# Kernel optimization log

Hardware: AMD Instinct MI355X
Metric: run time of the kernel (lower is better)

Reference implementation:

```python
import jax
import jax.numpy as jnp
from jax import lax
import numpy as np


D_MODEL = 4096
BATCH = 1
SEQ = 8192
DEPTH = 1

CHUNK = 64
Q_BLOCK = 128
EPS = 1e-6
D_MIX = D_MODEL
LRU_WIDTH = D_MIX // 2
LRU_BLOCKS = 16
LRU_BLOCK_DIM = LRU_WIDTH // LRU_BLOCKS
CONV_WIDTH = 4
LRU_C = 8.0
MLA_HEADS = 16
QK_NOPE_DIM = 128
QK_ROPE_DIM = 64
QK_HEAD_DIM = QK_NOPE_DIM + QK_ROPE_DIM
V_HEAD_DIM = (D_MIX - LRU_WIDTH) // MLA_HEADS
Q_LORA_RANK = 1024
KV_LORA_RANK = 512
ROPE_THETA = 10000.0
D_FF = ((8 * D_MODEL // 3 + 255) // 256) * 256
IN_SPLITS = (LRU_WIDTH, LRU_WIDTH, Q_LORA_RANK, KV_LORA_RANK, QK_ROPE_DIM)
IN_COLS = sum(IN_SPLITS)
N_MOD = 6


def rms_norm(x, g):
    xf = x.astype(jnp.float32)
    y = xf * lax.rsqrt(jnp.mean(xf * xf, axis=-1, keepdims=True) + EPS)
    return (y * g.astype(jnp.float32)).astype(x.dtype)


def split_cols(t, sizes):
    offs = np.cumsum(sizes)[:-1].tolist()
    return jnp.split(t, offs, axis=-1)


def causal_depthwise_conv(x, w, b):
    S = x.shape[1]
    xp = jnp.pad(x, ((0, 0), (CONV_WIDTH - 1, 0), (0, 0)))
    y = b
    for k in range(CONV_WIDTH):
        y = y + xp[:, k:k + S, :] * w[k]
    return y


def block_diag_linear(x, w, b):
    B, S, _ = x.shape
    xb = x.reshape(B, S, LRU_BLOCKS, LRU_BLOCK_DIM)
    return jnp.einsum('bsni,nij->bsnj', xb, w).reshape(B, S, LRU_WIDTH) + b


def rg_lru(x, w_a, b_a, w_x, b_x, lam):
    r = jax.nn.sigmoid(block_diag_linear(x, w_a, b_a).astype(jnp.float32))
    i = jax.nn.sigmoid(block_diag_linear(x, w_x, b_x).astype(jnp.float32))
    log_a = -LRU_C * r * jax.nn.softplus(-lam.astype(jnp.float32))
    a = jnp.exp(log_a)
    u = jnp.sqrt(-jnp.expm1(2.0 * log_a)) * (i * x.astype(jnp.float32))

    def combine(left, right):
        a1, b1 = left
        a2, b2 = right
        return a1 * a2, a2 * b1 + b2

    _, h = lax.associative_scan(combine, (a, u), axis=1)
    return h.astype(x.dtype)


def rope_angles(positions):
    inv_freq = ROPE_THETA ** (-jnp.arange(0, QK_ROPE_DIM, 2, dtype=jnp.float32) / QK_ROPE_DIM)
    ang = positions.astype(jnp.float32)[..., None] * inv_freq
    return jnp.cos(ang), jnp.sin(ang)


def apply_rope(x, cos, sin):
    xf = x.astype(jnp.float32)
    x1, x2 = jnp.split(xf, 2, axis=-1)
    return jnp.concatenate([x1 * cos - x2 * sin, x2 * cos + x1 * sin], axis=-1).astype(x.dtype)


def mla(q_lat, kv_lat, k_rope, positions, g_q, w_q_up, g_kv, w_kv_up):
    B, S, _ = q_lat.shape
    q = jnp.dot(rms_norm(q_lat, g_q), w_q_up).reshape(B, S, MLA_HEADS, QK_HEAD_DIM)
    q_nope, q_pe = q[..., :QK_NOPE_DIM], q[..., QK_NOPE_DIM:]
    kv = jnp.dot(rms_norm(kv_lat, g_kv), w_kv_up).reshape(B, S, MLA_HEADS, QK_NOPE_DIM + V_HEAD_DIM)
    k_nope, v = kv[..., :QK_NOPE_DIM], kv[..., QK_NOPE_DIM:]
    cos, sin = rope_angles(positions)
    q_pe = apply_rope(q_pe, cos[:, :, None, :], sin[:, :, None, :])
    k_pe = apply_rope(k_rope, cos, sin)
    scale = QK_HEAD_DIM ** -0.5
    nqb = S // Q_BLOCK
    qn = q_nope.reshape(B, nqb, Q_BLOCK, MLA_HEADS, QK_NOPE_DIM).transpose(1, 0, 2, 3, 4)
    qp = q_pe.reshape(B, nqb, Q_BLOCK, MLA_HEADS, QK_ROPE_DIM).transpose(1, 0, 2, 3, 4)
    k_chunk = jnp.arange(S) // CHUNK

    def block(args):
        qb, qn_b, qp_b = args
        s = (jnp.einsum('bqhd,bkhd->bhqk', qn_b, k_nope)
             + jnp.einsum('bqhr,bkr->bhqk', qp_b, k_pe)).astype(jnp.float32) * scale
        q_chunk = (qb * Q_BLOCK + jnp.arange(Q_BLOCK)) // CHUNK
        mask = k_chunk[None, :] <= q_chunk[:, None]
        s = jnp.where(mask[None, None], s, -jnp.inf)
        p = jax.nn.softmax(s, axis=-1)
        return jnp.einsum('bhqk,bkhd->bqhd', p.astype(v.dtype), v)

    o = lax.map(block, (jnp.arange(nqb), qn, qp))
    return o.transpose(1, 0, 2, 3, 4).reshape(B, S, MLA_HEADS * V_HEAD_DIM)


def setup_inputs(seed: int = 0) -> dict:
    key = jax.random.key(seed)
    ks = jax.random.split(key, 32)

    def nrm(k, shape, scale):
        return jax.random.normal(k, shape, jnp.float32) * scale

    def gain(k, n):
        return 1.0 + 0.02 * jax.random.normal(k, (DEPTH, n), jnp.float32)

    x = jax.random.normal(ks[0], (BATCH, SEQ, D_MODEL), jnp.float32)
    c = jax.random.normal(ks[1], (BATCH, D_MODEL), jnp.float32)
    offset = jax.random.randint(ks[2], (BATCH, 1), 0, 4096, dtype=jnp.int32)
    positions = (offset + jnp.arange(SEQ, dtype=jnp.int32)[None, :]).astype(jnp.int32)
    u = jax.random.uniform(ks[3], (DEPTH, LRU_WIDTH), jnp.float32, minval=0.9, maxval=0.999)
    s = u ** (1.0 / LRU_C)
    lru_lambda = jnp.log(s) - jnp.log1p(-s)
    return {
        'x': x,
        'c': c,
        'positions': positions,
        'w_mod': nrm(ks[4], (DEPTH, D_MODEL, N_MOD * D_MODEL), 0.5 * D_MODEL ** -0.5),
        'b_mod': nrm(ks[5], (DEPTH, N_MOD * D_MODEL), 0.02),
        'g_pre_mix': gain(ks[6], D_MODEL),
        'w_in': nrm(ks[7], (DEPTH, D_MODEL, IN_COLS), D_MODEL ** -0.5),
        'conv_w': nrm(ks[8], (DEPTH, CONV_WIDTH, LRU_WIDTH), CONV_WIDTH ** -0.5),
        'conv_b': nrm(ks[9], (DEPTH, LRU_WIDTH), 0.02),
        'lru_w_a': nrm(ks[10], (DEPTH, LRU_BLOCKS, LRU_BLOCK_DIM, LRU_BLOCK_DIM), LRU_BLOCK_DIM ** -0.5),
        'lru_b_a': nrm(ks[11], (DEPTH, LRU_WIDTH), 0.02),
        'lru_w_x': nrm(ks[12], (DEPTH, LRU_BLOCKS, LRU_BLOCK_DIM, LRU_BLOCK_DIM), LRU_BLOCK_DIM ** -0.5),
        'lru_b_x': nrm(ks[13], (DEPTH, LRU_WIDTH), 0.02),
        'lru_lambda': lru_lambda,
        'g_q_lat': gain(ks[14], Q_LORA_RANK),
        'w_q_up': nrm(ks[15], (DEPTH, Q_LORA_RANK, MLA_HEADS * QK_HEAD_DIM), Q_LORA_RANK ** -0.5),
        'g_kv_lat': gain(ks[16], KV_LORA_RANK),
        'w_kv_up': nrm(ks[17], (DEPTH, KV_LORA_RANK, MLA_HEADS * (QK_NOPE_DIM + V_HEAD_DIM)), KV_LORA_RANK ** -0.5),
        'g_lru_out': gain(ks[18], LRU_WIDTH),
        'g_mla_out': gain(ks[19], MLA_HEADS * V_HEAD_DIM),
        'w_out': nrm(ks[20], (DEPTH, D_MIX, D_MODEL), D_MIX ** -0.5),
        'g_post_mix': gain(ks[21], D_MODEL),
        'g_pre_ffn': gain(ks[22], D_MODEL),
        'w_gate': nrm(ks[23], (DEPTH, D_MODEL, D_FF), D_MODEL ** -0.5),
        'w_up': nrm(ks[24], (DEPTH, D_MODEL, D_FF), D_MODEL ** -0.5),
        'w_down': nrm(ks[25], (DEPTH, D_FF, D_MODEL), D_FF ** -0.5),
        'g_post_ffn': gain(ks[26], D_MODEL),
    }


def reference(x, c, positions, w_mod, b_mod, g_pre_mix, w_in, conv_w, conv_b, lru_w_a, lru_b_a,
              lru_w_x, lru_b_x, lru_lambda, g_q_lat, w_q_up, g_kv_lat, w_kv_up, g_lru_out, g_mla_out,
              w_out, g_post_mix, g_pre_ffn, w_gate, w_up, w_down, g_post_ffn):
    for l in range(DEPTH):
        mod = jnp.dot(jax.nn.silu(c), w_mod[l]) + b_mod[l]
        sh_a, sc_a, gt_a, sh_f, sc_f, gt_f = [m[:, None, :] for m in jnp.split(mod, N_MOD, axis=-1)]

        h = rms_norm(x, g_pre_mix[l]) * (1.0 + sc_a) + sh_a
        proj = jnp.dot(h, w_in[l])
        xr, gr, q_lat, kv_lat, k_rope = split_cols(proj, IN_SPLITS)
        xr = causal_depthwise_conv(xr, conv_w[l], conv_b[l])
        y_lru = rg_lru(xr, lru_w_a[l], lru_b_a[l], lru_w_x[l], lru_b_x[l], lru_lambda[l]) * jax.nn.gelu(gr)
        y_mla = mla(q_lat, kv_lat, k_rope, positions, g_q_lat[l], w_q_up[l], g_kv_lat[l], w_kv_up[l])
        y = jnp.concatenate([rms_norm(y_lru, g_lru_out[l]), rms_norm(y_mla, g_mla_out[l])], axis=-1)
        y = jnp.dot(y, w_out[l])
        x = x + gt_a * rms_norm(y, g_post_mix[l])

        h = rms_norm(x, g_pre_ffn[l]) * (1.0 + sc_f) + sh_f
        f = jnp.dot(jax.nn.silu(jnp.dot(h, w_gate[l])) * jnp.dot(h, w_up[l]), w_down[l])
        x = x + gt_f * rms_norm(f, g_post_ffn[l])
    return x
```

## Files before the change

kernel.hip:

```cpp
#include <hip/hip_runtime.h>
#include <cstdio>
#include <cstdint>

#ifndef LAUNCH_LIST
#define LAUNCH_LIST {0, 12}
#endif

#define LAS __attribute__((address_space(3)))
#define GAS __attribute__((address_space(1)))
typedef unsigned short bf16_t;
typedef short bf16x8 __attribute__((ext_vector_type(8)));
typedef float f32x4 __attribute__((ext_vector_type(4)));
typedef float f32x2 __attribute__((ext_vector_type(2)));
typedef float f32x16 __attribute__((ext_vector_type(16)));
typedef unsigned u32x4 __attribute__((ext_vector_type(4)));
typedef unsigned u32x2 __attribute__((ext_vector_type(2)));
typedef short s16x4 __attribute__((ext_vector_type(4)));

constexpr int S_ = 8192, DM = 4096, NIN = 5696, NINP = 5888, LRUW = 2048, QL = 1024, KVL = 512, ROPE = 64;
constexpr int NH = 16, NOPE = 128, VD = 128, DFF = 11008, NGU = 2 * DFF, NMOD = 6 * DM;
constexpr int COL_GR = 2048, COL_QL = 4096, COL_KVL = 5120, COL_KR = 5632;
constexpr int LDK = DM + 64;
constexpr float EPS = 1e-6f;
constexpr float QSCALE = 0.07216878364870322f * 1.4426950408889634f;

__device__ __forceinline__ unsigned cvt_pk_bf16(float lo, float hi) { unsigned r; asm volatile("v_cvt_pk_bf16_f32 %0, %1, %2" : "=v"(r) : "v"(lo), "v"(hi)); return r; }
__device__ __forceinline__ float bflo(unsigned w) { return __uint_as_float(w << 16); }
__device__ __forceinline__ float bfhi(unsigned w) { return __uint_as_float(w & 0xffff0000u); }
__device__ __forceinline__ float bf1(bf16_t b) { return __uint_as_float((unsigned)b << 16); }
__device__ __forceinline__ float wave_sum(float v) {
#pragma unroll
    for (int o = 1; o < 64; o <<= 1) v += __shfl_xor(v, o);
    return v;
}
__device__ __forceinline__ float sigmoidf_(float z) { return 1.0f / (1.0f + __expf(-z)); }
__device__ __forceinline__ float gelu_tanh(float x) { const float z = 0.7978845608028654f * (x + 0.044715f * x * x * x); const float t = 1.0f - 2.0f / (1.0f + __expf(2.0f * z)); return 0.5f * x * (1.0f + t); }

__device__ __forceinline__ void glds16(const void* sbase, unsigned voff, unsigned lds_dst) {
    unsigned keep;
    asm volatile("s_mov_b32 %0, m0\n\ts_mov_b32 m0, %3\n\ts_nop 0\n\tglobal_load_lds_dwordx4 %1, %2\n\ts_mov_b32 m0, %0" : "=&s"(keep) : "v"(voff), "s"(sbase), "s"(lds_dst) : "memory");
}
namespace pg8 {
constexpr int BM = 256, BK = 64, HALF = 128, HTB = HALF * BK * 2, STAGE_BYTES = 8 * HTB, NXCD = 8, WGM = 8;
__host__ __device__ __forceinline__ int lds_byte(int r, int c) { const int st = (r >> 4) * 2 + (c >> 5), rr = r & 15, cc = c & 31, ob = rr * 64 + cc * 2; return st * 1024 + (ob ^ (((ob >> 9) & 1) << 5)); }
__host__ __device__ __forceinline__ void stage_rc(int b, int& R, int& C) { const int st = b / 1024, sb = b % 1024, swz = sb ^ (((sb >> 9) & 1) << 5); R = (st >> 1) * 16 + swz / 64; C = (st & 1) * 32 + (swz % 64) / 2; }
// ... 180 lines not shown
#pragma unroll
            for (int m = 0; m < 4; ++m) { bf16_t* rowp = H + (size_t)(row0 + ai * HALF + m * 16) * DFF + col0;
                float h[8];
#pragma unroll
                for (int n = 0; n < 2; ++n)
#pragma unroll
                    for (int e = 0; e < 4; ++e) { const float gv = acc[ai][0][m][n][e], uv = acc[ai][1][m][n][e]; h[4 * n + e] = gv * __builtin_amdgcn_rcpf(1.0f + __expf(-gv)) * uv; }
                u32x4 w; w.x = cvt_pk_bf16(h[0], h[1]); w.y = cvt_pk_bf16(h[2], h[3]); w.z = cvt_pk_bf16(h[4], h[5]); w.w = cvt_pk_bf16(h[6], h[7]);
                *(u32x4*)rowp = w; }
    }
};
}

constexpr size_t MiB = 1u << 20;
constexpr size_t WS_CTL = 0, CTL_ZERO_BYTES = 1 * MiB;
constexpr size_t WS_MODP = 1 * MiB;
constexpr size_t WS_MOD = 3 * MiB;
constexpr size_t WS_CS = 4 * MiB;
constexpr size_t WS_RSQ = 6 * MiB;
constexpr size_t WS_RSKV = 6 * MiB + 65536;
constexpr size_t WS_RS1 = 6 * MiB + 131072;
constexpr size_t WS_CA = 7 * MiB;
constexpr size_t WS_CH = 7 * MiB + 512 * 1024;
constexpr size_t WS_WIN = 1100 * MiB;
constexpr size_t WS_WQ = 54 * MiB;
constexpr size_t WS_WKV = 60 * MiB;
constexpr size_t WS_WG = 64 * MiB;
constexpr size_t WS_WOUT = 1148 * MiB;
constexpr size_t WS_WGU = 1182 * MiB;
constexpr size_t WS_WDN = 270 * MiB;
constexpr size_t WS_XN = 1358 * MiB;
constexpr size_t WS_PROJ = 420 * MiB;
constexpr size_t WS_XC = 512 * MiB;
constexpr size_t WS_QN = 544 * MiB;
constexpr size_t WS_QPE = 576 * MiB;
constexpr size_t WS_KT = 592 * MiB;
constexpr size_t WS_VT = 624 * MiB;
constexpr size_t WS_KPE = 656 * MiB;
constexpr size_t WS_HLOC = 658 * MiB;
constexpr size_t WS_PP = 690 * MiB;
constexpr size_t WS_Y = 1424 * MiB;
constexpr size_t WS_YO = 786 * MiB;
constexpr size_t WS_H = 850 * MiB;
constexpr size_t WS_F = 1022 * MiB;
constexpr size_t WS_END = 1490 * MiB;
constexpr int CW_BAR = 4096;

constexpr int RING_OFF = 0, RING_BYTES = 131072;
constexpr int FILL_OFF = 131072;
constexpr int LDS_BYTES = 163840;
constexpr int LDSCTL_OFF = 135168;
constexpr int NWAVES = 8;

#define LDS_WAIT() asm volatile("s_waitcnt lgkmcnt(0)" ::: "memory")
#define VM_WAIT() asm volatile("s_waitcnt vmcnt(0)" ::: "memory")

#define XB_TMO      128
#define XB_XCNT(j)  (256  + 64 * (j))
#define XB_XSUB(j)  (1280 + 64 * (j))
#define XB_XGEN(j)  (2304 + 64 * (j))
#define XB_TOP      3328
#define XB_TOPGEN   3392
#define XCD_BAR_WORDS 3456
#define XB_SPIN_CAP (1u << 18)
__device__ __forceinline__ unsigned xb_ld(unsigned* p)              { return __hip_atomic_load(p, __ATOMIC_RELAXED, __HIP_MEMORY_SCOPE_AGENT); }
__device__ __forceinline__ unsigned xb_add(unsigned* p, unsigned v) { return __hip_atomic_fetch_add(p, v, __ATOMIC_RELAXED, __HIP_MEMORY_SCOPE_AGENT); }
__device__ __forceinline__ unsigned xb_xcc_id() { return (unsigned)__builtin_amdgcn_s_getreg((3 << 11) | 20) & 0xFu; }
#define XB_SPIN(cond, bar) do { unsigned _sp = 0; while (cond) { __builtin_amdgcn_s_sleep(1); \
// ... 41 lines not shown
            XB_SPIN(xb_ld(&bar[XB_XGEN(b.x)]) == gen, bar);
            __builtin_amdgcn_fence(__ATOMIC_ACQUIRE, "agent");
            asm volatile("s_waitcnt vmcnt(0)" ::: "memory");
        }
    }
    __syncthreads();
}

struct Frame {
    LAS unsigned char* lds;
    int wave, vcu, G;
    float* out;
    unsigned char* ws;
};
#define WSP(T, off) ((T*)(F.ws + (off)))
__device__ __forceinline__ int lane_id() { return (int)__builtin_amdgcn_mbcnt_hi(~0u, __builtin_amdgcn_mbcnt_lo(~0u, 0u)); }
template <int OFF> __device__ __forceinline__ const float* arg_ptr() {
    unsigned long long p; const unsigned long long k = (unsigned long long)__builtin_amdgcn_kernarg_segment_ptr();
    asm volatile("s_load_dwordx2 %0, %1, %2\n\ts_waitcnt lgkmcnt(0)" : "=s"(p) : "s"(k), "i"(OFF));
    return (const float*)p;
}
#define INP(i) arg_ptr<8 * (i)>()

constexpr int WGU_KB_P0A = 46;
struct TrIt { const float* src; bf16_t* dst; const float* ks; int ldw, K; };
__device__ __forceinline__ void tr_load(const TrIt& t, f32x4 (&v)[8], int lane) {
    const int kr = lane >> 3, c4 = lane & 7;
#pragma unroll
    for (int i = 0; i < 8; ++i) v[i] = __builtin_nontemporal_load((const GAS f32x4*)(t.src + (size_t)(kr + 8 * i) * t.ldw + 4 * c4));
}
__device__ __forceinline__ void tr_put(const TrIt& t, f32x4 (&v)[8], LAS float* scr, int lane) {
    const int kr = lane >> 3, c4 = lane & 7;
    if (t.ks) {
#pragma unroll
        for (int i = 0; i < 8; ++i) v[i] *= t.ks[kr + 8 * i];
    }
#pragma unroll
    for (int i = 0; i < 8; ++i) { LAS float* d = scr + (kr + 8 * i) * 33 + 4 * c4; d[0] = v[i][0]; d[1] = v[i][1]; d[2] = v[i][2]; d[3] = v[i][3]; }
    LDS_WAIT(); asm volatile("" ::: "memory");
    const int c = lane & 7;
#pragma unroll
    for (int j = 0; j < 4; ++j) { const int n = (lane >> 3) + 8 * j; const LAS float* s = scr + (8 * c) * 33 + n;
        u32x4 o; o.x = cvt_pk_bf16(s[0 * 33], s[1 * 33]); o.y = cvt_pk_bf16(s[2 * 33], s[3 * 33]); o.z = cvt_pk_bf16(s[4 * 33], s[5 * 33]); o.w = cvt_pk_bf16(s[6 * 33], s[7 * 33]);
        *(GAS u32x4*)(t.dst + (size_t)n * t.K + 8 * c) = o; }
    LDS_WAIT(); asm volatile("" ::: "memory");
}
__device__ __forceinline__ TrIt tr_mk(const float* W, int ldw, int c0, bf16_t* WT, int K, int n0, int k0, const float* kscale) {
    TrIt t; t.src = W + (size_t)k0 * ldw + c0; t.dst = WT + (size_t)n0 * K + k0; t.ks = kscale ? kscale + k0 : nullptr; t.ldw = ldw; t.K = K; return t; }
__device__ __forceinline__ TrIt tr_plain(const float* W, int N, bf16_t* WT, int K, int r) { const int nnb = N / 32, nb = r % nnb, kb = r / nnb; return tr_mk(W, N, nb * 32, WT, K, nb * 32, kb * 64, nullptr); }
#define TR_RUN(DECODE, first, stride, count, scr) do { const int ln_ = lane_id(); f32x4 va_[8], vb_[8]; TrIt cur_, nxt_; int r_ = (first); \
        if (r_ < (count)) { { const int r = r_; cur_ = (DECODE); } tr_load(cur_, va_, ln_); } \
        for (; r_ < (count); r_ += (stride)) { const bool hn_ = r_ + (stride) < (count); \
            if (hn_) { { const int r = r_ + (stride); nxt_ = (DECODE); } tr_load(nxt_, vb_, ln_); } \
            tr_put(cur_, va_, (scr), ln_); \
            if (hn_) { cur_ = nxt_; _Pragma("unroll") for (int i_ = 0; i_ < 8; ++i_) va_[i_] = vb_[i_]; } } } while (0)
__device__ __forceinline__ TrIt wgu_item(const float* wg, const float* wu, bf16_t* WT, int r, int kb0) {
    const int nb = r % 688, kb = kb0 + r / 688, t = nb >> 3, q = nb & 7;
    return tr_mk((q < 4) ? wg : wu, DFF, t * 128 + (q & 3) * 32, WT, LDK, nb * 32, kb * 64, nullptr); }
__device__ __forceinline__ TrIt p0a_decode(Frame& F, int r) {
    constexpr int I_WIN = (NIN / 32) * (DM / 64), I_WQ = 96 * (QL / 64), I_WKV = 128 * (KVL / 64), I_WGU = (NGU / 32) * WGU_KB_P0A;
    if (r < I_WIN) return tr_plain(INP(6), NIN, WSP(bf16_t, WS_WIN), LDK, r);
    r -= I_WIN;
    if (r < I_WQ) { const int nb = r % 96, kb = r / 96; int src;
        if (nb < 64) src = (nb >> 2) * 192 + (nb & 3) * 32; else { const int q = nb - 64, T = q >> 3, half = (q >> 2) & 1, hh = q & 3; src = (4 * T + hh) * 192 + 128 + half * 32; }
        return tr_mk(INP(15), NH * 192, src, WSP(bf16_t, WS_WQ), QL, nb * 32, kb * 64, INP(14)); }
    r -= I_WQ;
    if (r < I_WKV) { const int nb = r % 128, kb = r / 128; return tr_mk(INP(17), NH * 256, nb * 32, WSP(bf16_t, WS_WKV), KVL, nb * 32, kb * 64, INP(16)); }
    r -= I_WKV;
    if (r < I_WGU) return wgu_item(INP(23), INP(24), WSP(bf16_t, WS_WGU), r, 0);
    r -= I_WGU;
    { const int kb = r & 1, jb = (r >> 1) & 3, gate = (r >> 3) & 1, n = r >> 4;
      return tr_mk((gate ? INP(11) : INP(9)) + (size_t)n * 16384, 128, jb * 32, WSP(bf16_t, WS_WG) + (size_t)(n * 256 + gate * 128) * 128, 128, jb * 32, kb * 64, nullptr); }
}
__device__ __forceinline__ void p0a_prep(Frame& F) {
    LAS float* scr = (LAS float*)(F.lds + RING_OFF + F.wave * 16384);
    const int gw = F.vcu * NWAVES + F.wave, NGW = F.G * NWAVES;
    {
        const float* cvec = INP(1); const GAS f32x4* W4 = (const GAS f32x4*)INP(3); f32x4* MP = WSP(f32x4, WS_MODP);
        for (int task = gw; task < 96 * 16; task += NGW) {
            const int cg = task % 96, ks = task / 96;
            f32x4 acc = (f32x4){0.f, 0.f, 0.f, 0.f};
            const GAS f32x4* wp = W4 + (size_t)(ks * 256) * (NMOD / 4) + cg * 64 + lane_id();
#pragma unroll 8
            for (int k = 0; k < 256; ++k) { const float cv = cvec[ks * 256 + k]; const float sv = cv / (1.0f + __expf(-cv)); acc += __builtin_nontemporal_load(wp + (size_t)k * (NMOD / 4)) * sv; }
            MP[(size_t)ks * (NMOD / 4) + cg * 64 + lane_id()] = acc;
        }
    }
    {
        const int* pos = (const int*)INP(2); f32x2* CS = WSP(f32x2, WS_CS);
        for (int idx = gw * 64 + lane_id(); idx < S_ * 32; idx += NGW * 64) {
            const int t = idx >> 5, j = idx & 31;
            const float inv = (float)exp(-(double)j * (9.210340371976184 / 32.0));
            const float ang = (float)pos[t] * inv;
            const double rev = (double)ang * 0.15915494309189535; const double fr = rev - rint(rev);
            const float frf = (float)fr;
            CS[idx] = (f32x2){__builtin_amdgcn_cosf(frf), __builtin_amdgcn_sinf(frf)};
        }
    }
    constexpr int NITEMS = (NIN / 32) * (DM / 64) + 96 * (QL / 64) + 128 * (KVL / 64) + (NGU / 32) * WGU_KB_P0A + 16 * 2 * 4 * 2;
    TR_RUN(p0a_decode(F, r), gw, NGW, NITEMS, scr);
}

__device__ __forceinline__ float mod_col(const float* MP, const float* bmod, int col) {
    float s = bmod[col];
#pragma unroll
    for (int ks = 0; ks < 16; ++ks) s += MP[(size_t)ks * NMOD + col];
    return s;
}
__device__ __forceinline__ void p0b_xn(Frame& F) {
    const float* MP = WSP(float, WS_MODP); const float* bmod = INP(4);
    LAS float* cA = (LAS float*)(F.lds + RING_OFF); LAS float* cB = cA + DM;
    for (int ch = (F.wave * 64 + lane_id()); ch < DM; ch += NWAVES * 64) { const float sh = mod_col(MP, bmod, ch), sc = mod_col(MP, bmod, DM + ch); cA[ch] = INP(5)[ch] * (1.0f + sc); cB[ch] = sh; }
    { float* MOD = WSP(float, WS_MOD); for (int i = blockIdx.x * (NWAVES * 64) + (F.wave * 64 + lane_id()); i < NMOD; i += F.G * NWAVES * 64) MOD[i] = mod_col(MP, bmod, i); }
    __syncthreads();
    const int gw = F.vcu * NWAVES + F.wave, NGW = F.G * NWAVES;
    for (int row = gw; row < S_; row += NGW) {
        const GAS f32x4* xr = (const GAS f32x4*)(INP(0) + (size_t)row * DM) + lane_id();
        f32x4 v[16]; float s = 0.f;
#pragma unroll
        for (int j = 0; j < 16; ++j) { v[j] = xr[64 * j]; s += (v[j][0] * v[j][0] + v[j][1] * v[j][1]) + (v[j][2] * v[j][2] + v[j][3] * v[j][3]); }
        const float rstd = 1.0f / sqrtf(wave_sum(s) * (1.0f / DM) + EPS);
        u32x2* o8 = (u32x2*)(WSP(bf16_t, WS_XN) + (size_t)row * LDK) + lane_id();
#pragma unroll
        for (int j = 0; j < 16; ++j) { const f32x4 a = *(const LAS f32x4*)(cA + 4 * (lane_id() + 64 * j)), b = *(const LAS f32x4*)(cB + 4 * (lane_id() + 64 * j));
            const f32x4 h = v[j] * rstd * a + b; u32x2 w; w.x = cvt_pk_bf16(h[0], h[1]); w.y = cvt_pk_bf16(h[2], h[3]); o8[64 * j] = w; }
    }
    __syncthreads();
}

__device__ __forceinline__ void p2_thin(Frame& F) {
    const int gw = F.vcu * NWAVES + F.wave, NGW = F.G * NWAVES;
    const bf16_t* PROJ = WSP(bf16_t, WS_PROJ);
    for (int row = gw; row < S_; row += NGW) {
        const bf16_t* pr = PROJ + (size_t)row * NINP;
        { const u32x4* q = (const u32x4*)(pr + COL_QL) + 2 * lane_id(); float s = 0.f;
#pragma unroll
          for (int i = 0; i < 2; ++i) { const u32x4 w = q[i];
#pragma unroll
            for (int e = 0; e < 4; ++e) { const float a = bflo(w[e]), b = bfhi(w[e]); s += a * a + b * b; } }
          s = wave_sum(s); if (lane_id() == 0) WSP(float, WS_RSQ)[row] = 1.0f / sqrtf(s * (1.0f / QL) + EPS); }
        { const u32x4 w = ((const u32x4*)(pr + COL_KVL))[lane_id()]; float s = 0.f;
#pragma unroll
          for (int e = 0; e < 4; ++e) { const float a = bflo(w[e]), b = bfhi(w[e]); s += a * a + b * b; }
          s = wave_sum(s); if (lane_id() == 0) WSP(float, WS_RSKV)[row] = 1.0f / sqrtf(s * (1.0f / KVL) + EPS); }
        if (lane_id() < 32) { const float x1 = bf1(pr[COL_KR + lane_id()]), x2 = bf1(pr[COL_KR + 32 + lane_id()]); const f32x2 c = WSP(f32x2, WS_CS)[(size_t)row * 32 + lane_id()];
// ... 197 lines not shown
#pragma unroll
                for (int d = 0; d < 4; ++d)
#pragma unroll
                    for (int r = 0; r < 16; ++r) o[d][r] *= wsf[crow(r, hi)];
            }
            float ps = 0.f;
#pragma unroll
            for (int r = 0; r < 16; ++r) { p0[r] = __builtin_amdgcn_exp2f(p0[r] - m_reg); p1[r] = __builtin_amdgcn_exp2f(p1[r] - m_reg); ps += p0[r] + p1[r]; }
            { auto rr = __builtin_amdgcn_permlane32_swap(__float_as_uint(ps), __float_as_uint(ps), false, false); ps = __uint_as_float(rr[0]) + __uint_as_float(rr[1]); }
            l_reg += ps;
#define PK4(P, BASE, OUT) do { unsigned a0 = cvt_pk_bf16(P[BASE + 0], P[BASE + 1]), a1 = cvt_pk_bf16(P[BASE + 2], P[BASE + 3]);   \
    unsigned b0_ = cvt_pk_bf16(P[BASE + 4], P[BASE + 5]), b1_ = cvt_pk_bf16(P[BASE + 6], P[BASE + 7]);                              \
    auto r0 = __builtin_amdgcn_permlane32_swap(a0, b0_, false, false); auto r1 = __builtin_amdgcn_permlane32_swap(a1, b1_, false, false); \
    u32x4 w = {r0[0], r1[0], r0[1], r1[1]}; OUT = __builtin_bit_cast(bf16x8, w); } while (0)
            PK4(p0, 0, pa0); PK4(p0, 8, pa1); PK4(p1, 0, pa2); PK4(p1, 8, pa3);
#undef PK4
            if (!lag) pv_tile(o, vbase + vs_cur, pa0, pa1, pa2, pa3);
        }
        vs_prev = vs_cur; vs_cur = vs_next;
    }
    if (lag && NT - 1 < my_nt) pv_tile(o, vbase + vs_prev, pa0, pa1, pa2, pa3);
    if (hi == 0) wsf[32 + r32] = l_reg;
    asm volatile("s_waitcnt lgkmcnt(0)" ::: "memory");
    bf16_t* Yo = WSP(bf16_t, WS_Y) + (size_t)q0 * LDK + LRUW + h * 128;
#pragma unroll
    for (int r = 0; r < 16; ++r) { const int orow = crow(r, hi); const float rl = __builtin_amdgcn_rcpf(wsf[32 + orow]);
#pragma unroll
        for (int d0 = 0; d0 < 4; ++d0) Yo[(size_t)orow * LDK + d0 * 32 + r32] = (bf16_t)(cvt_pk_bf16(o[d0][r] * rl, 0.f) & 0xffffu); }
#undef ATT_DMA
#undef ATT_DMA1
}
__device__ __forceinline__ void attn_phase(Frame& F) {
    for (int uidx = F.vcu; uidx < 256; uidx += F.G) {
        const int h = uidx >> 4, s = uidx & 15;
        attn_unit(F, h, s);
        attn_unit(F, h, 31 - s);
    }
    asm volatile("s_waitcnt vmcnt(0) lgkmcnt(0)" ::: "memory"); __builtin_amdgcn_s_barrier();
}

__device__ __forceinline__ void p5_finalize(Frame& F) {
    LAS float* carry = (LAS float*)(F.lds + RING_OFF);
    const float* CA = WSP(float, WS_CA); const float* CH = WSP(float, WS_CH);
    const bf16_t* HL = WSP(bf16_t, WS_HLOC); const bf16_t* PPi = WSP(bf16_t, WS_PP); const bf16_t* PROJ = WSP(bf16_t, WS_PROJ);
    bf16_t* Y = WSP(bf16_t, WS_Y);
    const float* g_lru = INP(18); const float* g_mla = INP(19);
    for (int rb = F.vcu; rb < S_ / 32; rb += F.G) {
        const int chunk = rb >> 3;
        __syncthreads();
        { const int c4 = (F.wave * 64 + lane_id()) * 4; f32x4 st = (f32x4){0.f, 0.f, 0.f, 0.f};
          for (int c = 0; c < chunk; c += 8) {
              f32x4 a[8], hh[8];
#pragma unroll
              for (int i = 0; i < 8; ++i) { const int cc = (c + i < chunk) ? c + i : c; a[i] = *(const GAS f32x4*)((const GAS float*)CA + cc * LRUW + c4); hh[i] = *(const GAS f32x4*)((const GAS float*)CH + cc * LRUW + c4); }
#pragma unroll
              for (int i = 0; i < 8; ++i) if (c + i < chunk) st = a[i] * st + hh[i]; }
          *(LAS f32x4*)(carry + c4) = st; }
        __syncthreads();
        for (int rr = 0; rr < 4; rr += 2) {
            const int row0 = rb * 32 + F.wave * 4 + rr, ln = lane_id();
            u32x4 hl[2][4], pp[2][4], gr[2][4], ov[2][4];
#pragma unroll
            for (int q = 0; q < 2; ++q)
#pragma unroll
                for (int j = 0; j < 4; ++j) { const int c0 = 8 * (ln + 64 * j); const size_t row = (size_t)(row0 + q);
                    hl[q][j] = *(const GAS u32x4*)((const GAS bf16_t*)HL + row * LRUW + c0); pp[q][j] = *(const GAS u32x4*)((const GAS bf16_t*)PPi + row * LRUW + c0);
                    gr[q][j] = *(const GAS u32x4*)((const GAS bf16_t*)PROJ + row * NINP + COL_GR + c0); ov[q][j] = *(const GAS u32x4*)((const GAS bf16_t*)Y + row * LDK + LRUW + c0); }
#pragma unroll
            for (int q = 0; q < 2; ++q) {
                const size_t row = (size_t)(row0 + q);
                float y[4][8]; float ss = 0.f, s2 = 0.f;
#pragma unroll
                for (int j = 0; j < 4; ++j) { const int c0 = 8 * (ln + 64 * j);
                    const f32x4 ca = *(const LAS f32x4*)(carry + c0), cb = *(const LAS f32x4*)(carry + c0 + 4);
#pragma unroll
                    for (int e = 0; e < 4; ++e) { const float c_lo = (e < 2) ? ca[2 * e] : cb[2 * e - 4], c_hi = (e < 2) ? ca[2 * e + 1] : cb[2 * e - 3];
                        const float h0 = bflo(hl[q][j][e]) + bflo(pp[q][j][e]) * c_lo, h1 = bfhi(hl[q][j][e]) + bfhi(pp[q][j][e]) * c_hi;
                        const float y0 = h0 * gelu_tanh(bflo(gr[q][j][e])), y1 = h1 * gelu_tanh(bfhi(gr[q][j][e]));
                        y[j][2 * e] = y0; y[j][2 * e + 1] = y1; ss += y0 * y0 + y1 * y1;
                        const float a = bflo(ov[q][j][e]), b = bfhi(ov[q][j][e]); s2 += a * a + b * b; } }
                const float rstd = 1.0f / sqrtf(wave_sum(ss) * (1.0f / LRUW) + EPS), rstd2 = 1.0f / sqrtf(wave_sum(s2) * (1.0f / LRUW) + EPS);
#pragma unroll
                for (int j = 0; j < 4; ++j) { const int c0 = 8 * (ln + 64 * j); const f32x4 g0 = *(const f32x4*)(g_lru + c0), g1 = *(const f32x4*)(g_lru + c0 + 4), m0 = *(const f32x4*)(g_mla + c0), m1 = *(const f32x4*)(g_mla + c0 + 4);
                    u32x4 w; w.x = cvt_pk_bf16(y[j][0] * rstd * g0[0], y[j][1] * rstd * g0[1]); w.y = cvt_pk_bf16(y[j][2] * rstd * g0[2], y[j][3] * rstd * g0[3]);
                    w.z = cvt_pk_bf16(y[j][4] * rstd * g1[0], y[j][5] * rstd * g1[1]); w.w = cvt_pk_bf16(y[j][6] * rstd * g1[2], y[j][7] * rstd * g1[3]);
                    *(GAS u32x4*)((GAS bf16_t*)Y + row * LDK + c0) = w;
                    u32x4 v; v.x = cvt_pk_bf16(bflo(ov[q][j][0]) * rstd2 * m0[0], bfhi(ov[q][j][0]) * rstd2 * m0[1]); v.y = cvt_pk_bf16(bflo(ov[q][j][1]) * rstd2 * m0[2], bfhi(ov[q][j][1]) * rstd2 * m0[3]);
                    v.z = cvt_pk_bf16(bflo(ov[q][j][2]) * rstd2 * m1[0], bfhi(ov[q][j][2]) * rstd2 * m1[1]); v.w = cvt_pk_bf16(bflo(ov[q][j][3]) * rstd2 * m1[2], bfhi(ov[q][j][3]) * rstd2 * m1[3]);
                    *(GAS u32x4*)((GAS bf16_t*)Y + row * LDK + LRUW + c0) = v; }
            }
        }
    }
    __syncthreads();
}

__device__ __forceinline__ void p7_mid(Frame& F) {
    const float* MOD = WSP(float, WS_MOD);
    LAS float* cC = (LAS float*)(F.lds + RING_OFF); LAS float* cD = cC + DM; LAS float* cE = cD + DM;
    for (int ch = (F.wave * 64 + lane_id()); ch < DM; ch += NWAVES * 64) { cC[ch] = MOD[2 * DM + ch] * INP(21)[ch]; cD[ch] = INP(22)[ch] * (1.0f + MOD[4 * DM + ch]); cE[ch] = MOD[3 * DM + ch]; }
    __syncthreads();
    const int gw = F.vcu * NWAVES + F.wave, NGW = F.G * NWAVES;
    const bf16_t* YO = WSP(bf16_t, WS_YO); const float* xin = INP(0);
    for (int row = gw; row < S_; row += NGW) {
        u32x4 yv[8]; float s = 0.f;
#pragma unroll
        for (int j = 0; j < 8; ++j) { yv[j] = *(const u32x4*)(YO + (size_t)row * DM + 8 * (lane_id() + 64 * j));
#pragma unroll
            for (int e = 0; e < 4; ++e) { const float a = bflo(yv[j][e]), b = bfhi(yv[j][e]); s += a * a + b * b; } }
        const float rstd1 = 1.0f / sqrtf(wave_sum(s) * (1.0f / DM) + EPS);
        if (lane_id() == 0) WSP(float, WS_RS1)[row] = rstd1;
        f32x4 x1[8][2]; float s2 = 0.f;
#pragma unroll
        for (int j = 0; j < 8; ++j) { const int c0 = 8 * (lane_id() + 64 * j);
            const f32x4 xa = __builtin_nontemporal_load((const GAS f32x4*)(xin + (size_t)row * DM + c0)), xb = __builtin_nontemporal_load((const GAS f32x4*)(xin + (size_t)row * DM + c0 + 4));
            const f32x4 ca = *(const LAS f32x4*)(cC + c0), cb = *(const LAS f32x4*)(cC + c0 + 4);
            const f32x4 ya = (f32x4){bflo(yv[j][0]), bfhi(yv[j][0]), bflo(yv[j][1]), bfhi(yv[j][1])}, yb = (f32x4){bflo(yv[j][2]), bfhi(yv[j][2]), bflo(yv[j][3]), bfhi(yv[j][3])};
            const f32x4 a = xa + ca * ya * rstd1, b = xb + cb * yb * rstd1;
            x1[j][0] = a; x1[j][1] = b;
            s2 += (a[0] * a[0] + a[1] * a[1]) + (a[2] * a[2] + a[3] * a[3]) + (b[0] * b[0] + b[1] * b[1]) + (b[2] * b[2] + b[3] * b[3]); }
        const float rstd2 = 1.0f / sqrtf(wave_sum(s2) * (1.0f / DM) + EPS);
#pragma unroll
        for (int j = 0; j < 8; ++j) { const int c0 = 8 * (lane_id() + 64 * j);
            const f32x4 da = *(const LAS f32x4*)(cD + c0), db = *(const LAS f32x4*)(cD + c0 + 4), ea = *(const LAS f32x4*)(cE + c0), eb = *(const LAS f32x4*)(cE + c0 + 4);
            const f32x4 ha = x1[j][0] * rstd2 * da + ea, hb = x1[j][1] * rstd2 * db + eb;
            u32x4 w; w.x = cvt_pk_bf16(ha[0], ha[1]); w.y = cvt_pk_bf16(ha[2], ha[3]); w.z = cvt_pk_bf16(hb[0], hb[1]); w.w = cvt_pk_bf16(hb[2], hb[3]);
            *(u32x4*)(WSP(bf16_t, WS_XN) + (size_t)row * LDK + c0) = w; }
    }
    __syncthreads();
}

__device__ __forceinline__ void p10_final(Frame& F) {
    const float* MOD = WSP(float, WS_MOD);
    LAS float* cF = (LAS float*)(F.lds + RING_OFF); LAS float* cC = cF + DM;
    for (int ch = (F.wave * 64 + lane_id()); ch < DM; ch += NWAVES * 64) { cF[ch] = MOD[5 * DM + ch] * INP(26)[ch]; cC[ch] = MOD[2 * DM + ch] * INP(21)[ch]; }
    __syncthreads();
    const int gw = F.vcu * NWAVES + F.wave, NGW = F.G * NWAVES;
    const GAS bf16_t* FB = (const GAS bf16_t*)WSP(bf16_t, WS_F); const GAS bf16_t* YO = (const GAS bf16_t*)WSP(bf16_t, WS_YO); const GAS float* X = (const GAS float*)INP(0);
    for (int row = gw; row < S_; row += NGW) {
        u32x4 fv[8]; float s = 0.f;
#pragma unroll
        for (int j = 0; j < 8; ++j) { fv[j] = *(const GAS u32x4*)(FB + (size_t)row * DM + 8 * (lane_id() + 64 * j));
#pragma unroll
            for (int e = 0; e < 4; ++e) { const float a = bflo(fv[j][e]), b = bfhi(fv[j][e]); s += a * a + b * b; } }
        const float rstd = 1.0f / sqrtf(wave_sum(s) * (1.0f / DM) + EPS);
        const float rstd1 = WSP(float, WS_RS1)[row];
#pragma unroll
        for (int j = 0; j < 8; ++j) { const int c0 = 8 * (lane_id() + 64 * j);
            const f32x4 xa = __builtin_nontemporal_load((const GAS f32x4*)(X + (size_t)row * DM + c0)), xb = __builtin_nontemporal_load((const GAS f32x4*)(X + (size_t)row * DM + c0 + 4));
            const f32x4 ca = *(const LAS f32x4*)(cF + c0), cb = *(const LAS f32x4*)(cF + c0 + 4), da = *(const LAS f32x4*)(cC + c0), db = *(const LAS f32x4*)(cC + c0 + 4);
// ... 13 lines not shown
template <class Epi, bool ALIGN>
__device__ __forceinline__ void run_gemm(Frame& F, const pg8::Gemm& g, const Epi& E) {
    pg8::StaticOrder S; S.init(g.M, g.N, F.G, (int)blockIdx.x);
    pg8::gemm_phase<Epi, pg8::StaticOrder, ALIGN>(F.lds + RING_OFF, g, S, E);
}

__global__ void __launch_bounds__(NWAVES * 64, 2) mk_fwd(Args args) {
    extern __shared__ __attribute__((aligned(16))) unsigned char lds_raw[];
    Frame F;
    F.lds = (LAS unsigned char*)lds_raw;
    F.wave = __builtin_amdgcn_readfirstlane((int)threadIdx.x >> 6);
    F.G = gridDim.x; { const int bx = blockIdx.x; F.vcu = (F.G % 8 == 0) ? (bx % 8) * (F.G / 8) + bx / 8 : bx; }
    F.out = args.out; F.ws = args.ws;
    unsigned* bar_region = (unsigned*)(F.ws + WS_CTL) + CW_BAR + args.li * 4096;
    XcdBarrier bar = xcd_barrier_post(bar_region, bar_region + XCD_BAR_WORDS + 2 * blockIdx.x);
#define GRID_BAR() xcd_barrier(bar)
    const int lo = args.ph_lo, hi = args.ph_hi;
#define IN(k) (lo <= (k) && (k) < hi)
#define BOTH(k) (IN(k) && IN((k) + 1))

    if (IN(0)) { p0a_prep(F); if (BOTH(0)) GRID_BAR(); }
    if (IN(1)) { p0b_xn(F); if (BOTH(1)) GRID_BAR(); }
    if (IN(2)) {
        pg8::Gemm g{WSP(bf16_t, WS_XN), WSP(bf16_t, WS_WIN), S_, NINP, DM, LDK, LDK};
        pg8::EpiStore E{WSP(bf16_t, WS_PROJ), NINP};
        run_gemm<pg8::EpiStore, true>(F, g, E);
        const int first = ((S_ / 256) * (NINP / 256)) % F.G;
        if ((int)blockIdx.x >= first) { LAS float* scr = (LAS float*)(F.lds + RING_OFF + F.wave * 16384); const int lw = ((int)blockIdx.x - first) * NWAVES + F.wave, nlw = (F.G - first) * NWAVES;
            const float* wsrc = INP(20); TR_RUN(tr_plain(wsrc, DM, WSP(bf16_t, WS_WOUT), LDK, r), lw, nlw, 128 * (DM / 64), scr); }
        if (BOTH(2)) GRID_BAR();
    }
    if (IN(3)) { p2_thin(F); if (BOTH(3)) GRID_BAR(); }
    if (IN(4)) {
        { pg8::Gemm g{WSP(bf16_t, WS_PROJ) + COL_QL, WSP(bf16_t, WS_WQ), S_, NH * 192, QL, NINP, QL};
          pg8::EpiQ E{WSP(bf16_t, WS_QN), WSP(bf16_t, WS_QPE), WSP(float, WS_RSQ), WSP(f32x2, WS_CS)};
          run_gemm<pg8::EpiQ, true>(F, g, E);
          const int first = ((S_ / 256) * (NH * 192 / 256)) % F.G;
          if (first > 0 && (int)blockIdx.x >= first) { LAS float* scr = (LAS float*)(F.lds + RING_OFF + F.wave * 16384); const int lw = ((int)blockIdx.x - first) * NWAVES + F.wave, nlw = (F.G - first) * NWAVES;
              const float* wg = INP(23); const float* wu = INP(24); TR_RUN(wgu_item(wg, wu, WSP(bf16_t, WS_WGU), r, WGU_KB_P0A), lw, nlw, 688 * (64 - WGU_KB_P0A), scr); }
          else if (first == 0) { LAS float* scr = (LAS float*)(F.lds + RING_OFF + F.wave * 16384); const float* wg = INP(23); const float* wu = INP(24);
              TR_RUN(wgu_item(wg, wu, WSP(bf16_t, WS_WGU), r, WGU_KB_P0A), F.vcu * NWAVES + F.wave, F.G * NWAVES, 688 * (64 - WGU_KB_P0A), scr); }
          __syncthreads(); }
        { pg8::Gemm g{WSP(bf16_t, WS_PROJ) + COL_KVL, WSP(bf16_t, WS_WKV), S_, NH * 256, KVL, NINP, KVL};
          pg8::EpiKV E{WSP(bf16_t, WS_KT), WSP(bf16_t, WS_VT), WSP(float, WS_RSKV)};
          run_gemm<pg8::EpiKV, true>(F, g, E); }
        { const int gw = F.vcu * NWAVES + F.wave, NGW = F.G * NWAVES;
          for (int task = gw; task < 32 * 16 * 4; task += NGW) lru_task(F, task); }
        if (BOTH(4)) GRID_BAR();
    }
    if (IN(5)) { attn_phase(F); if (BOTH(5)) GRID_BAR(); }
    if (IN(6)) { p5_finalize(F); if (BOTH(6)) GRID_BAR(); }
    if (IN(7)) {
        pg8::Gemm g{WSP(bf16_t, WS_Y), WSP(bf16_t, WS_WOUT), S_, DM, DM, LDK, LDK};
        pg8::EpiStore E{WSP(bf16_t, WS_YO), DM};
        run_gemm<pg8::EpiStore, true>(F, g, E);
        if (BOTH(7)) GRID_BAR();
    }
    if (IN(8)) { p7_mid(F); if (BOTH(8)) GRID_BAR(); }
    if (IN(9)) {
        pg8::Gemm g{WSP(bf16_t, WS_XN), WSP(bf16_t, WS_WGU), S_, NGU, DM, LDK, LDK};
        pg8::EpiGU E{WSP(bf16_t, WS_H)};
        run_gemm<pg8::EpiGU, true>(F, g, E);
        const int first = ((S_ / 256) * (NGU / 256)) % F.G;
        if ((int)blockIdx.x >= first) { LAS float* scr = (LAS float*)(F.lds + RING_OFF + F.wave * 16384); const int lw = ((int)blockIdx.x - first) * NWAVES + F.wave, nlw = (F.G - first) * NWAVES;
            const float* wsrc = INP(25); TR_RUN(tr_plain(wsrc, DM, WSP(bf16_t, WS_WDN), DFF, r), lw, nlw, 128 * (DFF / 64), scr); }
        if (BOTH(9)) GRID_BAR();
    }
    if (IN(10)) {
        pg8::Gemm g{WSP(bf16_t, WS_H), WSP(bf16_t, WS_WDN), S_, DM, DFF, DFF, DFF};
        pg8::EpiStore E{WSP(bf16_t, WS_F), DM};
        run_gemm<pg8::EpiStore, true>(F, g, E);
        if (BOTH(10)) GRID_BAR();
    }
    if (IN(11)) { p10_final(F); }
#undef IN
#undef BOTH
}

extern "C" void kernel_launch(void* const* d_in, const int* in_sizes, int n_in, void* d_out, int out_size, void* d_ws, size_t ws_size, hipStream_t stream) {
    static int grid = 0;
    if (grid == 0) {
        if (n_in != 27 || in_sizes[0] != S_ * DM || out_size != S_ * DM || ws_size < WS_END) {
            fprintf(stderr, "kernel_launch: unexpected shapes: n_in %d in0 %d out %d ws %zu (need >= %zu)\n", n_in, n_in > 0 ? in_sizes[0] : -1, out_size, ws_size, (size_t)WS_END); grid = -1; return; }
        int dev = 0, cus = 0, per_cu = 0;
        if (hipGetDevice(&dev) != hipSuccess || hipDeviceGetAttribute(&cus, hipDeviceAttributeMultiprocessorCount, dev) != hipSuccess) { grid = -1; return; }
        if (hipFuncSetAttribute((const void*)mk_fwd, hipFuncAttributeMaxDynamicSharedMemorySize, LDS_BYTES) != hipSuccess) { fprintf(stderr, "kernel_launch: hipFuncSetAttribute failed\n"); grid = -1; return; }
        if (hipOccupancyMaxActiveBlocksPerMultiprocessor(&per_cu, (const void*)mk_fwd, NWAVES * 64, LDS_BYTES) != hipSuccess || per_cu < 1)
            fprintf(stderr, "kernel_launch: note: occupancy query reports %d workgroups per CU\n", per_cu);
        (void)hipGetLastError();
        grid = cus;
    }
    if (grid < 0) return;
    (void)hipMemsetAsync((char*)d_ws + WS_CTL, 0, CTL_ZERO_BYTES, stream);
    (void)hipMemsetAsync((char*)d_ws + WS_WIN + (size_t)NIN * LDK * 2, 0, (size_t)(NINP - NIN) * LDK * 2, stream);
    Args a{};
    for (int i = 0; i < 27; ++i) a.in[i] = (const float*)d_in[i];
    a.out = (float*)d_out; a.ws = (unsigned char*)d_ws;
    static const int launch_list[][2] = { LAUNCH_LIST };
    constexpr int n_launch = (int)(sizeof(launch_list) / sizeof(launch_list[0]));
    static_assert(n_launch <= 32 && (CW_BAR + 32 * 4096) * 4 <= (int)CTL_ZERO_BYTES, "barrier regions");
    for (int li = 0; li < n_launch; ++li) {
        a.ph_lo = launch_list[li][0]; a.ph_hi = launch_list[li][1]; a.li = li; a.pad = 0;
        hipLaunchKernelGGL(mk_fwd, dim3(grid), dim3(NWAVES * 64), LDS_BYTES, stream, a);
        const hipError_t le = hipPeekAtLastError();
        if (le != hipSuccess) { fprintf(stderr, "kernel_launch: launch %d failed: %s\n", li, hipGetErrorName(le)); break; }
    }
}
```

Measured before the change: 3.064 ms.

## Drop padded row stride for GEMM operands and move part of down-proj weight transpose to prep phase

Removes the padded leading dimension (DM+64) used for the normalized activations, the input, output and gate/up weight copies, and the mixer output buffer, storing them with a dense DM stride. Workspace buffers are relocated into a compacted layout with a smaller total size. It also moves the first 56 k-blocks of the down-projection weight transpose into the phase-0 prep work list, leaving only the rest to overlap with the gate/up GEMM tail. The padding likely existed to avoid LDS or channel conflicts, so dense strides risk bank or channel conflicts in the GEMM loads, while the rebalancing shortens the phase-9 tail.

```diff
diff --git a/kernel.hip b/kernel.hip
--- a/kernel.hip
+++ b/kernel.hip
@@ -20,7 +20,6 @@
 constexpr int S_ = 8192, DM = 4096, NIN = 5696, NINP = 5888, LRUW = 2048, QL = 1024, KVL = 512, ROPE = 64;
 constexpr int NH = 16, NOPE = 128, VD = 128, DFF = 11008, NGU = 2 * DFF, NMOD = 6 * DM;
 constexpr int COL_GR = 2048, COL_QL = 4096, COL_KVL = 5120, COL_KR = 5632;
-constexpr int LDK = DM + 64;
 constexpr float EPS = 1e-6f;
 constexpr float QSCALE = 0.07216878364870322f * 1.4426950408889634f;
 
@@ -247,14 +246,14 @@
 constexpr size_t WS_RS1 = 6 * MiB + 131072;
 constexpr size_t WS_CA = 7 * MiB;
 constexpr size_t WS_CH = 7 * MiB + 512 * 1024;
-constexpr size_t WS_WIN = 1100 * MiB;
+constexpr size_t WS_WIN = 8 * MiB;
 constexpr size_t WS_WQ = 54 * MiB;
 constexpr size_t WS_WKV = 60 * MiB;
 constexpr size_t WS_WG = 64 * MiB;
-constexpr size_t WS_WOUT = 1148 * MiB;
-constexpr size_t WS_WGU = 1182 * MiB;
+constexpr size_t WS_WOUT = 66 * MiB;
+constexpr size_t WS_WGU = 98 * MiB;
 constexpr size_t WS_WDN = 270 * MiB;
-constexpr size_t WS_XN = 1358 * MiB;
+constexpr size_t WS_XN = 356 * MiB;
 constexpr size_t WS_PROJ = 420 * MiB;
 constexpr size_t WS_XC = 512 * MiB;
 constexpr size_t WS_QN = 544 * MiB;
@@ -264,11 +263,11 @@
 constexpr size_t WS_KPE = 656 * MiB;
 constexpr size_t WS_HLOC = 658 * MiB;
 constexpr size_t WS_PP = 690 * MiB;
-constexpr size_t WS_Y = 1424 * MiB;
+constexpr size_t WS_Y = 722 * MiB;
 constexpr size_t WS_YO = 786 * MiB;
 constexpr size_t WS_H = 850 * MiB;
 constexpr size_t WS_F = 1022 * MiB;
-constexpr size_t WS_END = 1490 * MiB;
+constexpr size_t WS_END = 1086 * MiB;
 constexpr int CW_BAR = 4096;
 
 constexpr int RING_OFF = 0, RING_BYTES = 131072;
@@ -356,6 +355,7 @@
 }
 #define INP(i) arg_ptr<8 * (i)>()
 
+constexpr int WDN_KB_P0A = 56;
 constexpr int WGU_KB_P0A = 46;
 struct TrIt { const float* src; bf16_t* dst; const float* ks; int ldw, K; };
 __device__ __forceinline__ void tr_load(const TrIt& t, f32x4 (&v)[8], int lane) {
@@ -381,7 +381,7 @@
 }
 __device__ __forceinline__ TrIt tr_mk(const float* W, int ldw, int c0, bf16_t* WT, int K, int n0, int k0, const float* kscale) {
     TrIt t; t.src = W + (size_t)k0 * ldw + c0; t.dst = WT + (size_t)n0 * K + k0; t.ks = kscale ? kscale + k0 : nullptr; t.ldw = ldw; t.K = K; return t; }
-__device__ __forceinline__ TrIt tr_plain(const float* W, int N, bf16_t* WT, int K, int r) { const int nnb = N / 32, nb = r % nnb, kb = r / nnb; return tr_mk(W, N, nb * 32, WT, K, nb * 32, kb * 64, nullptr); }
+__device__ __forceinline__ TrIt tr_plain(const float* W, int N, bf16_t* WT, int K, int r, int kb0 = 0) { const int nnb = N / 32, nb = r % nnb, kb = kb0 + r / nnb; return tr_mk(W, N, nb * 32, WT, K, nb * 32, kb * 64, nullptr); }
 #define TR_RUN(DECODE, first, stride, count, scr) do { const int ln_ = lane_id(); f32x4 va_[8], vb_[8]; TrIt cur_, nxt_; int r_ = (first); \
         if (r_ < (count)) { { const int r = r_; cur_ = (DECODE); } tr_load(cur_, va_, ln_); } \
         for (; r_ < (count); r_ += (stride)) { const bool hn_ = r_ + (stride) < (count); \
@@ -390,10 +390,10 @@
             if (hn_) { cur_ = nxt_; _Pragma("unroll") for (int i_ = 0; i_ < 8; ++i_) va_[i_] = vb_[i_]; } } } while (0)
 __device__ __forceinline__ TrIt wgu_item(const float* wg, const float* wu, bf16_t* WT, int r, int kb0) {
     const int nb = r % 688, kb = kb0 + r / 688, t = nb >> 3, q = nb & 7;
-    return tr_mk((q < 4) ? wg : wu, DFF, t * 128 + (q & 3) * 32, WT, LDK, nb * 32, kb * 64, nullptr); }
+    return tr_mk((q < 4) ? wg : wu, DFF, t * 128 + (q & 3) * 32, WT, DM, nb * 32, kb * 64, nullptr); }
 __device__ __forceinline__ TrIt p0a_decode(Frame& F, int r) {
     constexpr int I_WIN = (NIN / 32) * (DM / 64), I_WQ = 96 * (QL / 64), I_WKV = 128 * (KVL / 64), I_WGU = (NGU / 32) * WGU_KB_P0A;
-    if (r < I_WIN) return tr_plain(INP(6), NIN, WSP(bf16_t, WS_WIN), LDK, r);
+    if (r < I_WIN) return tr_plain(INP(6), NIN, WSP(bf16_t, WS_WIN), DM, r);
     r -= I_WIN;
     if (r < I_WQ) { const int nb = r % 96, kb = r / 96; int src;
         if (nb < 64) src = (nb >> 2) * 192 + (nb & 3) * 32; else { const int q = nb - 64, T = q >> 3, half = (q >> 2) & 1, hh = q & 3; src = (4 * T + hh) * 192 + 128 + half * 32; }
@@ -403,6 +403,8 @@
     r -= I_WKV;
     if (r < I_WGU) return wgu_item(INP(23), INP(24), WSP(bf16_t, WS_WGU), r, 0);
     r -= I_WGU;
+    if (r < 128 * WDN_KB_P0A) return tr_plain(INP(25), DM, WSP(bf16_t, WS_WDN), DFF, r);
+    r -= 128 * WDN_KB_P0A;
     { const int kb = r & 1, jb = (r >> 1) & 3, gate = (r >> 3) & 1, n = r >> 4;
       return tr_mk((gate ? INP(11) : INP(9)) + (size_t)n * 16384, 128, jb * 32, WSP(bf16_t, WS_WG) + (size_t)(n * 256 + gate * 128) * 128, 128, jb * 32, kb * 64, nullptr); }
 }
@@ -431,7 +433,7 @@
             CS[idx] = (f32x2){__builtin_amdgcn_cosf(frf), __builtin_amdgcn_sinf(frf)};
         }
     }
-    constexpr int NITEMS = (NIN / 32) * (DM / 64) + 96 * (QL / 64) + 128 * (KVL / 64) + (NGU / 32) * WGU_KB_P0A + 16 * 2 * 4 * 2;
+    constexpr int NITEMS = (NIN / 32) * (DM / 64) + 96 * (QL / 64) + 128 * (KVL / 64) + (NGU / 32) * WGU_KB_P0A + 128 * WDN_KB_P0A + 16 * 2 * 4 * 2;
     TR_RUN(p0a_decode(F, r), gw, NGW, NITEMS, scr);
 }
 
@@ -454,7 +456,7 @@
 #pragma unroll
         for (int j = 0; j < 16; ++j) { v[j] = xr[64 * j]; s += (v[j][0] * v[j][0] + v[j][1] * v[j][1]) + (v[j][2] * v[j][2] + v[j][3] * v[j][3]); }
         const float rstd = 1.0f / sqrtf(wave_sum(s) * (1.0f / DM) + EPS);
-        u32x2* o8 = (u32x2*)(WSP(bf16_t, WS_XN) + (size_t)row * LDK) + lane_id();
+        u32x2* o8 = (u32x2*)(WSP(bf16_t, WS_XN) + (size_t)row * DM) + lane_id();
 #pragma unroll
         for (int j = 0; j < 16; ++j) { const f32x4 a = *(const LAS f32x4*)(cA + 4 * (lane_id() + 64 * j)), b = *(const LAS f32x4*)(cB + 4 * (lane_id() + 64 * j));
             const f32x4 h = v[j] * rstd * a + b; u32x2 w; w.x = cvt_pk_bf16(h[0], h[1]); w.y = cvt_pk_bf16(h[2], h[3]); o8[64 * j] = w; }
@@ -698,11 +700,11 @@
     if (lag && NT - 1 < my_nt) pv_tile(o, vbase + vs_prev, pa0, pa1, pa2, pa3);
     if (hi == 0) wsf[32 + r32] = l_reg;
     asm volatile("s_waitcnt lgkmcnt(0)" ::: "memory");
-    bf16_t* Yo = WSP(bf16_t, WS_Y) + (size_t)q0 * LDK + LRUW + h * 128;
+    bf16_t* Yo = WSP(bf16_t, WS_Y) + (size_t)q0 * DM + LRUW + h * 128;
 #pragma unroll
     for (int r = 0; r < 16; ++r) { const int orow = crow(r, hi); const float rl = __builtin_amdgcn_rcpf(wsf[32 + orow]);
 #pragma unroll
-        for (int d0 = 0; d0 < 4; ++d0) Yo[(size_t)orow * LDK + d0 * 32 + r32] = (bf16_t)(cvt_pk_bf16(o[d0][r] * rl, 0.f) & 0xffffu); }
+        for (int d0 = 0; d0 < 4; ++d0) Yo[(size_t)orow * DM + d0 * 32 + r32] = (bf16_t)(cvt_pk_bf16(o[d0][r] * rl, 0.f) & 0xffffu); }
 #undef ATT_DMA
 #undef ATT_DMA1
 }
@@ -741,7 +743,7 @@
 #pragma unroll
                 for (int j = 0; j < 4; ++j) { const int c0 = 8 * (ln + 64 * j); const size_t row = (size_t)(row0 + q);
                     hl[q][j] = *(const GAS u32x4*)((const GAS bf16_t*)HL + row * LRUW + c0); pp[q][j] = *(const GAS u32x4*)((const GAS bf16_t*)PPi + row * LRUW + c0);
-                    gr[q][j] = *(const GAS u32x4*)((const GAS bf16_t*)PROJ + row * NINP + COL_GR + c0); ov[q][j] = *(const GAS u32x4*)((const GAS bf16_t*)Y + row * LDK + LRUW + c0); }
+                    gr[q][j] = *(const GAS u32x4*)((const GAS bf16_t*)PROJ + row * NINP + COL_GR + c0); ov[q][j] = *(const GAS u32x4*)((const GAS bf16_t*)Y + row * DM + LRUW + c0); }
 #pragma unroll
             for (int q = 0; q < 2; ++q) {
                 const size_t row = (size_t)(row0 + q);
@@ -760,10 +762,10 @@
                 for (int j = 0; j < 4; ++j) { const int c0 = 8 * (ln + 64 * j); const f32x4 g0 = *(const f32x4*)(g_lru + c0), g1 = *(const f32x4*)(g_lru + c0 + 4), m0 = *(const f32x4*)(g_mla + c0), m1 = *(const f32x4*)(g_mla + c0 + 4);
                     u32x4 w; w.x = cvt_pk_bf16(y[j][0] * rstd * g0[0], y[j][1] * rstd * g0[1]); w.y = cvt_pk_bf16(y[j][2] * rstd * g0[2], y[j][3] * rstd * g0[3]);
                     w.z = cvt_pk_bf16(y[j][4] * rstd * g1[0], y[j][5] * rstd * g1[1]); w.w = cvt_pk_bf16(y[j][6] * rstd * g1[2], y[j][7] * rstd * g1[3]);
-                    *(GAS u32x4*)((GAS bf16_t*)Y + row * LDK + c0) = w;
+                    *(GAS u32x4*)((GAS bf16_t*)Y + row * DM + c0) = w;
                     u32x4 v; v.x = cvt_pk_bf16(bflo(ov[q][j][0]) * rstd2 * m0[0], bfhi(ov[q][j][0]) * rstd2 * m0[1]); v.y = cvt_pk_bf16(bflo(ov[q][j][1]) * rstd2 * m0[2], bfhi(ov[q][j][1]) * rstd2 * m0[3]);
                     v.z = cvt_pk_bf16(bflo(ov[q][j][2]) * rstd2 * m1[0], bfhi(ov[q][j][2]) * rstd2 * m1[1]); v.w = cvt_pk_bf16(bflo(ov[q][j][3]) * rstd2 * m1[2], bfhi(ov[q][j][3]) * rstd2 * m1[3]);
-                    *(GAS u32x4*)((GAS bf16_t*)Y + row * LDK + LRUW + c0) = v; }
+                    *(GAS u32x4*)((GAS bf16_t*)Y + row * DM + LRUW + c0) = v; }
             }
         }
     }
@@ -800,7 +802,7 @@
             const f32x4 da = *(const LAS f32x4*)(cD + c0), db = *(const LAS f32x4*)(cD + c0 + 4), ea = *(const LAS f32x4*)(cE + c0), eb = *(const LAS f32x4*)(cE + c0 + 4);
             const f32x4 ha = x1[j][0] * rstd2 * da + ea, hb = x1[j][1] * rstd2 * db + eb;
             u32x4 w; w.x = cvt_pk_bf16(ha[0], ha[1]); w.y = cvt_pk_bf16(ha[2], ha[3]); w.z = cvt_pk_bf16(hb[0], hb[1]); w.w = cvt_pk_bf16(hb[2], hb[3]);
-            *(u32x4*)(WSP(bf16_t, WS_XN) + (size_t)row * LDK + c0) = w; }
+            *(u32x4*)(WSP(bf16_t, WS_XN) + (size_t)row * DM + c0) = w; }
     }
     __syncthreads();
 }
@@ -860,12 +862,12 @@
     if (IN(0)) { p0a_prep(F); if (BOTH(0)) GRID_BAR(); }
     if (IN(1)) { p0b_xn(F); if (BOTH(1)) GRID_BAR(); }
     if (IN(2)) {
-        pg8::Gemm g{WSP(bf16_t, WS_XN), WSP(bf16_t, WS_WIN), S_, NINP, DM, LDK, LDK};
+        pg8::Gemm g{WSP(bf16_t, WS_XN), WSP(bf16_t, WS_WIN), S_, NINP, DM, DM, DM};
         pg8::EpiStore E{WSP(bf16_t, WS_PROJ), NINP};
         run_gemm<pg8::EpiStore, true>(F, g, E);
         const int first = ((S_ / 256) * (NINP / 256)) % F.G;
         if ((int)blockIdx.x >= first) { LAS float* scr = (LAS float*)(F.lds + RING_OFF + F.wave * 16384); const int lw = ((int)blockIdx.x - first) * NWAVES + F.wave, nlw = (F.G - first) * NWAVES;
-            const float* wsrc = INP(20); TR_RUN(tr_plain(wsrc, DM, WSP(bf16_t, WS_WOUT), LDK, r), lw, nlw, 128 * (DM / 64), scr); }
+            const float* wsrc = INP(20); TR_RUN(tr_plain(wsrc, DM, WSP(bf16_t, WS_WOUT), DM, r), lw, nlw, 128 * (DM / 64), scr); }
         if (BOTH(2)) GRID_BAR();
     }
     if (IN(3)) { p2_thin(F); if (BOTH(3)) GRID_BAR(); }
@@ -889,19 +891,19 @@
     if (IN(5)) { attn_phase(F); if (BOTH(5)) GRID_BAR(); }
     if (IN(6)) { p5_finalize(F); if (BOTH(6)) GRID_BAR(); }
     if (IN(7)) {
-        pg8::Gemm g{WSP(bf16_t, WS_Y), WSP(bf16_t, WS_WOUT), S_, DM, DM, LDK, LDK};
+        pg8::Gemm g{WSP(bf16_t, WS_Y), WSP(bf16_t, WS_WOUT), S_, DM, DM, DM, DM};
         pg8::EpiStore E{WSP(bf16_t, WS_YO), DM};
         run_gemm<pg8::EpiStore, true>(F, g, E);
         if (BOTH(7)) GRID_BAR();
     }
     if (IN(8)) { p7_mid(F); if (BOTH(8)) GRID_BAR(); }
     if (IN(9)) {
-        pg8::Gemm g{WSP(bf16_t, WS_XN), WSP(bf16_t, WS_WGU), S_, NGU, DM, LDK, LDK};
+        pg8::Gemm g{WSP(bf16_t, WS_XN), WSP(bf16_t, WS_WGU), S_, NGU, DM, DM, DM};
         pg8::EpiGU E{WSP(bf16_t, WS_H)};
         run_gemm<pg8::EpiGU, true>(F, g, E);
         const int first = ((S_ / 256) * (NGU / 256)) % F.G;
         if ((int)blockIdx.x >= first) { LAS float* scr = (LAS float*)(F.lds + RING_OFF + F.wave * 16384); const int lw = ((int)blockIdx.x - first) * NWAVES + F.wave, nlw = (F.G - first) * NWAVES;
-            const float* wsrc = INP(25); TR_RUN(tr_plain(wsrc, DM, WSP(bf16_t, WS_WDN), DFF, r), lw, nlw, 128 * (DFF / 64), scr); }
+            const float* wsrc = INP(25); TR_RUN(tr_plain(wsrc, DM, WSP(bf16_t, WS_WDN), DFF, r, WDN_KB_P0A), lw, nlw, 128 * (DFF / 64 - WDN_KB_P0A), scr); }
         if (BOTH(9)) GRID_BAR();
     }
     if (IN(10)) {
@@ -930,7 +932,7 @@
     }
     if (grid < 0) return;
     (void)hipMemsetAsync((char*)d_ws + WS_CTL, 0, CTL_ZERO_BYTES, stream);
-    (void)hipMemsetAsync((char*)d_ws + WS_WIN + (size_t)NIN * LDK * 2, 0, (size_t)(NINP - NIN) * LDK * 2, stream);
+    (void)hipMemsetAsync((char*)d_ws + WS_WIN + (size_t)NIN * DM * 2, 0, (size_t)(NINP - NIN) * DM * 2, stream);
     Args a{};
     for (int i = 0; i < 27; ++i) a.in[i] = (const float*)d_in[i];
     a.out = (float*)d_out; a.ws = (unsigned char*)d_ws;
```

Result: no change. 3.048 ms, median of 3 (-0.5%).
